# Kernel tuning notes

Measured on AMD Instinct MI355X. Metric: run time of the kernel, lower is better.

## Reference

```python
"""One layer of a hybrid autoregressive decoder trunk with parallel gated branches.

A single pre-norm mixer sub-layer per layer: RMSNorm -> one combined input projection whose
columns are partitioned among three parallel branches plus the branch gates:
  A) mLSTM matrix memory (xLSTM): causal short conv + SiLU on q/k, exponential input gate,
     sigmoid forget gate, running-max stabiliser, chunkwise-parallel form, per-head layer norm,
     sigmoid output gate o.
  B) Retention (RetNet): rotary on q/k, fixed multi-scale per-head decay, chunkwise-recurrent form,
     per-head group norm.
  C) Cross-attention (4 heads) into 256 memory tokens mem.
Each branch is multiplied by its own SiLU gate path (Mamba-style widening), projected to D_MODEL,
merged with per-channel sigmoid gates (one per branch) computed from the normalised input, then
one output projection and a residual add. A final RMSNorm is applied.

Inputs: x (BATCH, SEQ, D_MODEL) f32, mem (BATCH, 256, D_MODEL) f32, positions (BATCH, SEQ) int32,
plus per-layer parameters stacked along a leading DEPTH axis.
Output: (BATCH, SEQ, D_MODEL).
"""
import jax, jax.numpy as jnp
from jax import lax
import numpy as np

D_MODEL = 2048
BATCH = 8
SEQ = 4096
DEPTH = 1

MEM_TOKENS = 256

ML_HEADS = 6
ML_DQK = 128
ML_DV = 256
ML_CONV = 4
ML_CHUNK = 64
RET_HEADS = 6
RET_DQK = 128
RET_DV = 256
RET_CHUNK = 64
XA_HEADS = 4
XA_DH = 256

ROPE_BASE = 10000.0
EPS = 1e-6
N_BRANCH = 3

ML_QK = ML_HEADS * ML_DQK
ML_V = ML_HEADS * ML_DV
RET_QK = RET_HEADS * RET_DQK
RET_V = RET_HEADS * RET_DV
XA_W = XA_HEADS * XA_DH

IN_SIZES = (ML_QK, ML_QK, ML_V, ML_V, ML_V, ML_HEADS, ML_HEADS,
            RET_QK, RET_QK, RET_V, RET_V, XA_W, XA_W, N_BRANCH * D_MODEL)
N_IN = sum(IN_SIZES)


def rmsnorm(x, g):
    xf = x.astype(jnp.float32)
    y = xf * lax.rsqrt(jnp.mean(xf * xf, axis=-1, keepdims=True) + EPS)
    return (y * g.astype(jnp.float32)).astype(x.dtype)


def head_layernorm(t, g):
    B, S, H, D = t.shape
    tf = t.astype(jnp.float32)
    mu = jnp.mean(tf, axis=-1, keepdims=True)
    var = jnp.mean(jnp.square(tf - mu), axis=-1, keepdims=True)
    y = ((tf - mu) * lax.rsqrt(var + EPS)).reshape(B, S, H * D)
    return y * g.astype(jnp.float32)


def split_heads(t, n_heads):
    B, S, W = t.shape
    return t.reshape(B, S, n_heads, W // n_heads)


def rope(t, positions):
    half = t.shape[-1] // 2
    freqs = ROPE_BASE ** (-jnp.arange(half, dtype=jnp.float32) / half)
    ang = positions.astype(jnp.float32)[..., None] * freqs
    cos = jnp.cos(ang)[:, :, None, :]
    sin = jnp.sin(ang)[:, :, None, :]
    tf = t.astype(jnp.float32)
    t1, t2 = tf[..., :half], tf[..., half:]
    return jnp.concatenate([t1 * cos - t2 * sin, t1 * sin + t2 * cos], axis=-1)


def causal_dwconv(u, w, b):
    K = w.shape[0]
    S = u.shape[1]
    up = jnp.pad(u, ((0, 0), (K - 1, 0), (0, 0)))
    y = b
    for k in range(K):
        y = y + up[:, k:k + S] * w[k]
    return y


def to_chunks(t, L):
    B, S, H, D = t.shape
    return t.reshape(B, S // L, L, H, D).transpose(1, 0, 3, 2, 4)


def from_chunks(t):
    NC, B, H, L, D = t.shape
    return t.transpose(1, 0, 3, 2, 4).reshape(B, NC * L, H, D)


def mlstm_chunkwise(q, k, v, i_pre, f_pre):
    """Stabilised mLSTM, chunkwise-parallel.
    q, k: (B, S, H, Dk); v: (B, S, H, Dv); i_pre, f_pre: (B, S, H). Returns (B, S, H, Dv) f32.
    State per head: C (Dk, Dv), n (Dk), m (scalar) with true C = exp(m) * C_stored.
    h_t = (C_t q_t) / max(|n_t . q_t|, 1), evaluated as stored-state ratio with bound exp(-m_t).
    """
    B, S, H, Dk = q.shape
    Dv = v.shape[-1]
    L = ML_CHUNK
    NC = S // L
    qc = to_chunks(q.astype(jnp.float32) * (Dk ** -0.5), L)
    kc = to_chunks(k.astype(jnp.float32), L)
    vc = to_chunks(v.astype(jnp.float32), L)
    ic = i_pre.astype(jnp.float32).reshape(B, NC, L, H).transpose(1, 0, 3, 2)
    lfc = jax.nn.log_sigmoid(f_pre.astype(jnp.float32)).reshape(B, NC, L, H).transpose(1, 0, 3, 2)
    causal = jnp.tril(jnp.ones((L, L), dtype=bool))

    def step(carry, xs):
        C, n, m = carry
        qb, kb, vb, ib, lfb = xs
        b = jnp.cumsum(lfb, axis=-1)
        g = b[..., -1]
        log_d = jnp.where(causal, b[..., :, None] - b[..., None, :] + ib[..., None, :], -jnp.inf)
        log_inter = b + m[..., None]
        m_row = jnp.maximum(log_inter, jnp.max(log_d, axis=-1))
        d = jnp.exp(log_d - m_row[..., None])
        s = jnp.einsum('bhld,bhsd->bhls', qb, kb) * d
        inter = jnp.exp(log_inter - m_row)
        num = jnp.einsum('bhls,bhsv->bhlv', s, vb) + inter[..., None] * jnp.einsum('bhld,bhdv->bhlv', qb, C)
        den = jnp.sum(s, axis=-1) + inter * jnp.einsum('bhld,bhd->bhl', qb, n)
        den = jnp.maximum(jnp.abs(den), jnp.exp(-m_row))
        h = num / den[..., None]
        log_w = g[..., None] - b + ib
        m_new = jnp.maximum(g + m, jnp.max(log_w, axis=-1))
        w = jnp.exp(log_w - m_new[..., None])
        decay = jnp.exp(g + m - m_new)
        kw = kb * w[..., None]
        C_new = decay[..., None, None] * C + jnp.einsum('bhsd,bhsv->bhdv', kw, vb)
        n_new = decay[..., None] * n + jnp.sum(kw, axis=2)
        return (C_new, n_new, m_new), h

    init = (jnp.zeros((B, H, Dk, Dv), jnp.float32),
            jnp.zeros((B, H, Dk), jnp.float32),
            jnp.zeros((B, H), jnp.float32))
    _, hc = lax.scan(step, init, (qc, kc, vc, ic, lfc))
    return from_chunks(hc)


def retention_chunkwise(q, k, v):
    """Multi-scale retention, chunkwise-recurrent.
    q, k: (B, S, H, Dk) (already rotated); v: (B, S, H, Dv). Returns (B, S, H, Dv) f32.
    o_t = sum_{s<=t} gamma_h^{t-s} (q_t . k_s) v_s with gamma_h = 1 - 2^{-5-h}.
    """
    B, S, H, Dk = q.shape
    Dv = v.shape[-1]
    L = RET_CHUNK
    log_gamma = jnp.asarray(np.log(1.0 - 2.0 ** (-5.0 - np.arange(H))), dtype=jnp.float32)
    pos = jnp.arange(L, dtype=jnp.float32)
    causal = jnp.tril(jnp.ones((L, L), dtype=bool))
    intra = jnp.where(causal, jnp.exp((pos[:, None] - pos[None, :]) * log_gamma[:, None, None]), 0.0)
    q_decay = jnp.exp((pos + 1.0) * log_gamma[:, None])
    k_decay = jnp.exp((L - 1.0 - pos) * log_gamma[:, None])
    chunk_decay = jnp.exp(L * log_gamma)
    qc = to_chunks(q.astype(jnp.float32), L)
    kc = to_chunks(k.astype(jnp.float32) * (Dk ** -0.5), L)
    vc = to_chunks(v.astype(jnp.float32), L)

    def step(R, xs):
        qb, kb, vb = xs
        s = jnp.einsum('bhld,bhsd->bhls', qb, kb) * intra
        o = jnp.einsum('bhls,bhsv->bhlv', s, vb) + q_decay[..., None] * jnp.einsum('bhld,bhdv->bhlv', qb, R)
        R_new = chunk_decay[:, None, None] * R + jnp.einsum('bhsd,bhsv->bhdv', kb * k_decay[..., None], vb)
        return R_new, o

    _, oc = lax.scan(step, jnp.zeros((B, H, Dk, Dv), jnp.float32), (qc, kc, vc))
    return from_chunks(oc)


def memory_cross_attention(q, mk, mv):
    B, S, H, D = q.shape
    scores = jnp.einsum('bshd,bmhd->bhsm', q.astype(jnp.float32), mk.astype(jnp.float32)) * (D ** -0.5)
    p = jax.nn.softmax(scores, axis=-1)
    o = jnp.einsum('bhsm,bmhd->bshd', p, mv.astype(jnp.float32))
    return o.reshape(B, S, H * D)


def setup_inputs(seed: int = 0) -> dict:
    key = jax.random.key(seed)
    ks = jax.random.split(key, 17)
    f32 = jnp.float32

    def nrm(k, shape, scale):
        return jax.random.normal(k, shape, f32) * scale

    x = nrm(ks[0], (BATCH, SEQ, D_MODEL), 1.0)
    mem = nrm(ks[1], (BATCH, MEM_TOKENS, D_MODEL), 1.0)
    positions = jnp.broadcast_to(jnp.arange(SEQ, dtype=jnp.int32), (BATCH, SEQ))
    ln_g = 1.0 + nrm(ks[2], (DEPTH, D_MODEL), 0.02)
    mem_ln_g = 1.0 + nrm(ks[3], (DEPTH, D_MODEL), 0.02)
    w_in = nrm(ks[4], (DEPTH, D_MODEL, N_IN), D_MODEL ** -0.5)
    f_off = sum(IN_SIZES[:6])
    b_in = nrm(ks[5], (DEPTH, N_IN), 0.01)
    b_in = b_in.at[:, f_off:f_off + ML_HEADS].add(jnp.linspace(3.0, 6.0, ML_HEADS, dtype=f32))
    conv_w = nrm(ks[6], (DEPTH, ML_CONV, 2 * ML_QK), ML_CONV ** -0.5)
    conv_b = nrm(ks[7], (DEPTH, 2 * ML_QK), 0.01)
    ml_hnorm_g = 1.0 + nrm(ks[8], (DEPTH, ML_V), 0.02)
    ret_hnorm_g = 1.0 + nrm(ks[9], (DEPTH, RET_V), 0.02)
    w_mem_kv = nrm(ks[10], (DEPTH, D_MODEL, 2 * XA_W), D_MODEL ** -0.5)
    w_br_ml = nrm(ks[11], (DEPTH, ML_V, D_MODEL), ML_V ** -0.5)
    w_br_ret = nrm(ks[12], (DEPTH, RET_V, D_MODEL), RET_V ** -0.5)
    w_br_xa = nrm(ks[13], (DEPTH, XA_W, D_MODEL), XA_W ** -0.5)
    w_out = nrm(ks[14], (DEPTH, D_MODEL, D_MODEL), D_MODEL ** -0.5)
    final_g = 1.0 + nrm(ks[15], (D_MODEL,), 0.02)
    return {"x": x, "mem": mem, "positions": positions, "ln_g": ln_g, "mem_ln_g": mem_ln_g,
            "w_in": w_in, "b_in": b_in, "conv_w": conv_w, "conv_b": conv_b,
            "ml_hnorm_g": ml_hnorm_g, "ret_hnorm_g": ret_hnorm_g, "w_mem_kv": w_mem_kv,
            "w_br_ml": w_br_ml, "w_br_ret": w_br_ret, "w_br_xa": w_br_xa, "w_out": w_out,
            "final_g": final_g}


def reference(x, mem, positions, ln_g, mem_ln_g, w_in, b_in, conv_w, conv_b, ml_hnorm_g,
              ret_hnorm_g, w_mem_kv, w_br_ml, w_br_ret, w_br_xa, w_out, final_g):
    B, S, _ = x.shape
    split_at = np.cumsum(IN_SIZES)[:-1].tolist()
    for layer in range(DEPTH):
        h = rmsnorm(x, ln_g[layer])
        proj = h @ w_in[layer] + b_in[layer]
        (ml_q, ml_k, ml_v, ml_o, ml_z, ml_i, ml_f,
         rt_q, rt_k, rt_v, rt_z, xa_q, xa_z, gate_pre) = jnp.split(proj, split_at, axis=-1)

        qk = jax.nn.silu(causal_dwconv(jnp.concatenate([ml_q, ml_k], axis=-1), conv_w[layer], conv_b[layer]))
        ml_qc, ml_kc = jnp.split(qk, 2, axis=-1)
        ml_h = mlstm_chunkwise(split_heads(ml_qc, ML_HEADS), split_heads(ml_kc, ML_HEADS),
                               split_heads(ml_v, ML_HEADS), ml_i, ml_f)
        ml_out = (head_layernorm(ml_h, ml_hnorm_g[layer]) * jax.nn.sigmoid(ml_o.astype(jnp.float32))
                  * jax.nn.silu(ml_z.astype(jnp.float32))).astype(x.dtype)

        rq = rope(split_heads(rt_q, RET_HEADS), positions)
        rk = rope(split_heads(rt_k, RET_HEADS), positions)
        rt_h = retention_chunkwise(rq, rk, split_heads(rt_v, RET_HEADS))
        rt_out = (head_layernorm(rt_h, ret_hnorm_g[layer])
                  * jax.nn.silu(rt_z.astype(jnp.float32))).astype(x.dtype)

        mn = rmsnorm(mem, mem_ln_g[layer])
        mk, mv = jnp.split(mn @ w_mem_kv[layer], 2, axis=-1)
        xa_h = memory_cross_attention(split_heads(xa_q, XA_HEADS), split_heads(mk, XA_HEADS),
                                      split_heads(mv, XA_HEADS))
        xa_out = (xa_h * jax.nn.silu(xa_z.astype(jnp.float32))).astype(x.dtype)

        gates = jax.nn.sigmoid(gate_pre).reshape(B, S, N_BRANCH, D_MODEL)
        merged = (gates[:, :, 0] * (ml_out @ w_br_ml[layer])
                  + gates[:, :, 1] * (rt_out @ w_br_ret[layer])
                  + gates[:, :, 2] * (xa_out @ w_br_xa[layer]))
        x = x + merged @ w_out[layer]
    return rmsnorm(x, final_g)
```

## Files before the change

### kernel.hip

```cpp
#include <hip/hip_runtime.h>
#include <hip/hip_cooperative_groups.h>
#include <cstdint>
#include <cstdio>
namespace cg = cooperative_groups;

#define LAS __attribute__((address_space(3)))
typedef unsigned short bf16_t;
typedef short bf16x8 __attribute__((ext_vector_type(8)));
typedef short s16x4 __attribute__((ext_vector_type(4)));
typedef float f32x4 __attribute__((ext_vector_type(4)));
typedef float f32x2 __attribute__((ext_vector_type(2)));
typedef unsigned u32x4 __attribute__((ext_vector_type(4)));
typedef unsigned u32x2 __attribute__((ext_vector_type(2)));
typedef int i32x4 __attribute__((ext_vector_type(4)));
typedef int i32x8 __attribute__((ext_vector_type(8)));
#define DI __device__ __forceinline__

constexpr int T = 32768, DM = 2048, SEQ = 4096, NB = 8;
constexpr int N_IN = 18956, NPAD = 19200;
constexpr int NT_P1 = 51;
constexpr int PN_GATE = 51;
constexpr int PN_KV = 75;
constexpr float EPS = 1e-6f;
constexpr int LDS_BYTES = 156 * 1024;
// ... 8 lines not shown
constexpr size_t WS_GDEC = WS_GS + 5 * GS_ARR * 4;
constexpr size_t WS_RV = WS_GDEC + 48 * 64 * 4;
constexpr size_t WS_WIN = WS_RV + 16384;
constexpr size_t WS_WKV = WS_WIN + (size_t)NPAD * DM * 2;
constexpr size_t WS_WML = WS_WKV + (size_t)2048 * 2048 * 2;
constexpr size_t WS_WRET = WS_WML + (size_t)2048 * 1536 * 2;
constexpr size_t WS_WXA = WS_WRET + (size_t)2048 * 1536 * 2;
constexpr size_t WS_WOUT = WS_WXA + (size_t)2048 * 1024 * 2;
constexpr size_t WS_MKV = WS_WOUT + (size_t)2048 * 2048 * 2;
constexpr size_t WS_BIG = WS_MKV + (size_t)2048 * 2048 * 2;
constexpr size_t SZ15 = (size_t)T * 1536 * 2, SZ10 = (size_t)T * 1024 * 2;
constexpr size_t SZ20 = (size_t)T * 2048 * 2;
constexpr size_t WS_V1 = WS_BIG, WS_QK2 = WS_V1 + SZ15, WS_V2 = WS_QK2 + SZ15;
constexpr size_t WS_O1 = WS_V2 + SZ15, WS_Q3 = WS_O1 + SZ15;
constexpr size_t WS_Z1 = WS_Q3 + SZ10, WS_Z2 = WS_Z1 + SZ15, WS_Z3 = WS_Z2 + SZ15;
constexpr size_t WS_QK1 = WS_Z3 + SZ10;
constexpr size_t WS_H8 = WS_QK1 + SZ20;
constexpr size_t WS_END = WS_H8 + (size_t)T * DM;
constexpr size_t WS_G0 = WS_QK1, WS_G12 = WS_V1, WS_MERGED = WS_O1;
static_assert(2 * SZ20 <= 3 * SZ15 && SZ20 <= SZ15 + SZ10, "overlays");
constexpr size_t DO_H = 0, DO_MN = (size_t)T * DM * 2, DO_QKC = DO_MN + (size_t)2048 * 2048 * 2;
constexpr size_t DO_WG8 = DO_QKC + (size_t)T * 1536 * 2;
constexpr size_t DO_WO8 = DO_WG8 + (size_t)6144 * 2048;
constexpr size_t DO_WX8 = DO_WO8 + (size_t)3584 * 2048;
static_assert(DO_WX8 + (size_t)2048 * 1024 <= (size_t)T * DM * 4, "d_out scratch");
constexpr size_t DO_XA8 = DO_H;

struct Params {
    const float* x; const float* mem; const int* pos; const float* ln_g; const float* mem_ln_g; const float* w_in; const float* b_in;
    const float* conv_w; const float* conv_b; const float* ml_g; const float* ret_g; const float* w_kv; const float* w_ml; const float* w_ret;
    const float* w_xa; const float* w_out; const float* fin_g; float* out; unsigned char* ws;
};

typedef __bf16 bf16v2_t __attribute__((ext_vector_type(2)));
DI unsigned cvt_pk_bf16(float lo, float hi) { const f32x2 v = {lo, hi}; const bf16v2_t r = __builtin_convertvector(v, bf16v2_t); return __builtin_bit_cast(unsigned, r); }
DI float bf2f(unsigned short b) { return __uint_as_float((unsigned)b << 16); }
DI float bflo(unsigned u) { return __uint_as_float(u << 16); }
DI float bfhi(unsigned u) { return __uint_as_float(u & 0xffff0000u); }
DI float sigmoidf_(float v) { return __builtin_amdgcn_rcpf(1.0f + __builtin_amdgcn_exp2f(-1.4426950408889634f * v)); }
DI float siluf_(float v) { return v * __builtin_amdgcn_rcpf(1.0f + __builtin_amdgcn_exp2f(-1.4426950408889634f * v)); }
#define LBAR() do { asm volatile("s_waitcnt lgkmcnt(0)" ::: "memory"); __builtin_amdgcn_s_barrier(); asm volatile("" ::: "memory"); } while (0)
DI float wave_sum(float v) { for (int o = 32; o > 0; o >>= 1) v += __shfl_xor(v, o); return v; }
DI s16x4 tr_read(unsigned lds_addr) { s16x4 r; asm volatile("ds_read_b64_tr_b16 %0, %1\n\ts_waitcnt lgkmcnt(0)" : "=&v"(r) : "v"(lds_addr) : "memory"); return r; }
DI void tr_read8(s16x4 (&o)[8], unsigned a0, unsigned a1, unsigned a2, unsigned a3, unsigned a4, unsigned a5, unsigned a6, unsigned a7) {
    asm volatile("ds_read_b64_tr_b16 %0, %8\n\tds_read_b64_tr_b16 %1, %9\n\tds_read_b64_tr_b16 %2, %10\n\tds_read_b64_tr_b16 %3, %11\n\tds_read_b64_tr_b16 %4, %12\n\tds_read_b64_tr_b16 %5, %13\n\tds_read_b64_tr_b16 %6, %14\n\tds_read_b64_tr_b16 %7, %15\n\ts_waitcnt lgkmcnt(0)"
                 : "=&v"(o[0]), "=&v"(o[1]), "=&v"(o[2]), "=&v"(o[3]), "=&v"(o[4]), "=&v"(o[5]), "=&v"(o[6]), "=&v"(o[7])
                 : "v"(a0), "v"(a1), "v"(a2), "v"(a3), "v"(a4), "v"(a5), "v"(a6), "v"(a7) : "memory");
}
DI int opaque_tid() { int t = threadIdx.x; asm volatile("" : "+v"(t)); return t; }
#define MFMA16(a, b, c) __builtin_amdgcn_mfma_f32_16x16x32_bf16((a), (b), (c), 0, 0, 0)

namespace pg8 {
constexpr int BM = 256, BK = 64, HALF = 128, HTB = HALF * BK * 2, STAGE_BYTES = 8 * HTB, NXCD = 8, WGM = 8;
DI int lds_byte(int r, int c) { const int st = (r >> 4) * 2 + (c >> 5), rr = r & 15, cc = c & 31, ob = rr * 64 + cc * 2; return st * 1024 + (ob ^ (((ob >> 9) & 1) << 5)); }
DI void stage_rc(int b, int& R, int& C) { const int st = b / 1024, sb = b % 1024, swz = sb ^ (((sb >> 9) & 1) << 5); R = (st >> 1) * 16 + swz / 64; C = (st & 1) * 32 + (swz % 64) / 2; }
DI int perm32(int rho) { const int n = rho >> 4, i = rho & 15; return 8 * (i >> 2) + 4 * n + (i & 3); }
struct Unit { int pm, pn; };
struct Gemm { const bf16_t* A; const bf16_t* Bt; int K; int ntile = 0; int sca = 0x7F7F7F7F; };
struct Order {
    int nM, nN, nwg, G, c, pn_off, extra, pm0x, pn0x, skip_lo, skip_n, skip2_lo, skip2_n;
    DI void init(int nM_, int nN_, int G_, int c_, int pn_off_, int extra_ = 0, int pm0x_ = 0, int pn0x_ = 0) { nM = nM_; nN = nN_; nwg = nM * nN; G = G_; c = c_; pn_off = pn_off_; extra = extra_; pm0x = pm0x_; pn0x = pn0x_; skip_lo = 0; skip_n = 0; skip2_lo = 0; skip2_n = 0; }
    DI bool next(int i, Unit& u) const {
        long L = (long)i * G + c;
        if (L < nwg) {
            int wgid = (int)L; { const int q = nwg / NXCD, r = nwg % NXCD, xcd = wgid % NXCD, off = wgid / NXCD; wgid = (xcd < r ? xcd * (q + 1) : r * (q + 1) + (xcd - r) * q) + off; }
            const int nig = WGM * nN, gid = wgid / nig, fm = gid * WGM, gsz = (nM - fm) < WGM ? (nM - fm) : WGM;
            u.pm = fm + ((wgid % nig) % gsz); u.pn = pn_off + (wgid % nig) / gsz; if (skip_n && u.pn >= skip_lo) u.pn += skip_n; if (skip2_n && u.pn >= skip2_lo) u.pn += skip2_n; return true;
        }
        L -= nwg; if (L >= extra) return false;
        u.pm = pm0x + (int)(L >> 3); u.pn = pn0x + (int)(L & 7); return true;
    }
};

template <bool FP8 = false, class Epi>
DI void gemm_phase(LAS unsigned char* lds, const Gemm g, const Order& S, const Epi& E) {
    const int tid = opaque_tid(), wid = __builtin_amdgcn_readfirstlane(tid >> 6), lane = tid & 63, wr = wid >> 2, wc = wid & 3, fr = lane & 15, fq = lane >> 4;
    const int K = g.K, nt = g.ntile ? g.ntile : K / BK;
    unsigned voffA[2], voffB[2];
#pragma unroll
    for (int i = 0; i < 2; ++i) { int R, C; stage_rc(tid * 16 + i * 8192, R, C); const int Rb = (R & ~31) + perm32(R & 31);
        voffA[i] = (unsigned)(R * K + C) * 2u; voffB[i] = (unsigned)(Rb * K + C) * 2u; }
    const size_t kstep = (size_t)(BK * 2);
    const size_t hstep = (size_t)HALF * K * 2;
    const size_t tstep = 2 * hstep;
    const unsigned ldsw = (unsigned)wid * 1024u;
    const int aoff = lds_byte(wr * 64 + fr, fq * 8), boff = lds_byte(wc * 32 + fr, fq * 8);
#define PG8_SA(b, h) (((b) * 2 + (h)) * HTB)
#define PG8_SB(b, h) ((4 + (b) * 2 + (h)) * HTB)
#define PG8_STAGE(bufoff, gbase, voff) do { _Pragma("unroll") for (int _i = 0; _i < 2; ++_i) \
        __builtin_amdgcn_global_load_lds((const unsigned*)((const char*)(gbase) + (voff)[_i]), (LAS unsigned*)(lds + (bufoff) + ldsw + _i * 8192), 16, 0, 0); } while (0)
#define PG8_LD16(off) (*(const LAS i32x4*)(lds + (off)))
#define PG8_LDA(dst, b, h) do { if constexpr (FP8) { _Pragma("unroll") for (int m = 0; m < 4; ++m) dst##8[m] = __builtin_shufflevector(PG8_LD16(PG8_SA(b, h) + aoff + m * 2048), PG8_LD16(PG8_SA(b, h) + aoff + m * 2048 + 1024), 0, 1, 2, 3, 4, 5, 6, 7); } \
        else { _Pragma("unroll") for (int m = 0; m < 4; ++m) _Pragma("unroll") for (int k = 0; k < 2; ++k) dst[m][k] = *(const LAS bf16x8*)(lds + PG8_SA(b, h) + aoff + m * 2048 + k * 1024); } } while (0)
#define PG8_LDB(dst, b, h) do { if constexpr (FP8) { _Pragma("unroll") for (int n = 0; n < 2; ++n) dst##8[n] = __builtin_shufflevector(PG8_LD16(PG8_SB(b, h) + boff + n * 2048), PG8_LD16(PG8_SB(b, h) + boff + n * 2048 + 1024), 0, 1, 2, 3, 4, 5, 6, 7); } \
        else { _Pragma("unroll") for (int n = 0; n < 2; ++n) _Pragma("unroll") for (int k = 0; k < 2; ++k) dst[n][k] = *(const LAS bf16x8*)(lds + PG8_SB(b, h) + boff + n * 2048 + k * 1024); } } while (0)
#define PG8_MMA(ai, bj, At, Bt) do { __builtin_amdgcn_s_setprio(1); \
        if constexpr (FP8) { _Pragma("unroll") for (int m = 0; m < 4; ++m) _Pragma("unroll") for (int n = 0; n < 2; ++n) \
            asm volatile("v_mfma_scale_f32_16x16x128_f8f6f4 %0, %1, %2, %0, %3, %4 op_sel_hi:[0,0,0]" : "+v"(acc[ai][bj][m][n]) : "v"(Bt##8[n]), "v"(At##8[m]), "v"(sc_w), "v"(sc_1)); } \
        else { _Pragma("unroll") for (int m = 0; m < 4; ++m) _Pragma("unroll") for (int n = 0; n < 2; ++n) _Pragma("unroll") for (int k = 0; k < 2; ++k) \
            acc[ai][bj][m][n] = __builtin_amdgcn_mfma_f32_16x16x32_bf16(Bt[n][k], At[m][k], acc[ai][bj][m][n], 0, 0, 0); } \
        __builtin_amdgcn_s_setprio(0); } while (0)
#define PG8_WAIT_V(n) asm volatile("s_waitcnt vmcnt(" #n ")" ::: "memory")
#define PG8_WAIT_L(n) asm volatile("s_waitcnt lgkmcnt(" #n ")" ::: "memory")
#define PG8_BAR __builtin_amdgcn_s_barrier()
#define PG8_SCHED __builtin_amdgcn_sched_barrier(0)
    Unit cur, nxt; int ui = 0;
    if (!S.next(0, cur)) return;
    f32x4 acc[2][2][4][2];
#pragma unroll
    for (int a = 0; a < 2; ++a)
#pragma unroll
        for (int b = 0; b < 2; ++b)
#pragma unroll
            for (int m = 0; m < 4; ++m)
#pragma unroll
                for (int n = 0; n < 2; ++n) acc[a][b][m][n] = (f32x4){0.f, 0.f, 0.f, 0.f};
    bf16x8 At[4][2], B0[2][2], B1[2][2];
    const int sc_w = 0x79797979, sc_1 = g.sca;
    i32x8 At8[4], B08[2], B18[2];
    const char* cA = (const char*)g.A + (size_t)cur.pm * tstep; const char* cB = (const char*)g.Bt + (size_t)cur.pn * tstep;
    PG8_STAGE(PG8_SB(0, 0), cB, voffB); PG8_STAGE(PG8_SB(0, 1), cB + hstep, voffB); PG8_STAGE(PG8_SA(0, 0), cA, voffA); PG8_STAGE(PG8_SA(0, 1), cA + hstep, voffA);
// ... 30 lines not shown
                for (int m = 0; m < 4; ++m)
#pragma unroll
                    for (int n = 0; n < 2; ++n) acc[a][b][m][n] = (f32x4){0.f, 0.f, 0.f, 0.f};
        cur = nxt; cA = nA; cB = nB; ++ui;
        if (wr == 1) PG8_BAR;
    }
    PG8_WAIT_V(0);
    PG8_BAR;
#undef PG8_SA
#undef PG8_SB
#undef PG8_STAGE
#undef PG8_LDA
#undef PG8_LD16
#undef PG8_LDB
#undef PG8_MMA
#undef PG8_WAIT_V
#undef PG8_WAIT_L
#undef PG8_BAR
#undef PG8_SCHED
}
typedef f32x4 Acc[2][2][4][2];

struct EpiProj {
    unsigned char* ws; const float* bias; int shift_lo, shift;
    DI void operator()(const Acc& acc, const Unit& u, int wr, int wc, int fr, int fq) const {
        int row0 = u.pm * BM + wr * 64 + fr; const int pn = u.pn >= shift_lo ? u.pn + shift : u.pn;
        bf16_t* base; int ldc, ct; const float* bp = bias + pn * BM;
        if (u.pm >= 128) { base = (bf16_t*)(ws + WS_MKV); ldc = 2048; ct = pn - PN_KV; row0 -= T; bp = nullptr; }
        else if (pn < 6) { base = (bf16_t*)(ws + WS_QK1); ldc = 1536; ct = pn; }
        else if (pn < 12) { base = (bf16_t*)(ws + WS_V1); ldc = 1536; ct = pn - 6; }
        else if (pn < 18) { base = (bf16_t*)(ws + WS_QK2); ldc = 1536; ct = pn - 12; }
        else if (pn < 24) { base = (bf16_t*)(ws + WS_V2); ldc = 1536; ct = pn - 18; }
        else if (pn < 30) { base = (bf16_t*)(ws + WS_O1); ldc = 1536; ct = pn - 24; }
        else if (pn < 34) { base = (bf16_t*)(ws + WS_Q3); ldc = 1024; ct = pn - 30; }
        else if (pn < 40) { base = (bf16_t*)(ws + WS_Z1); ldc = 1536; ct = pn - 34; }
        else if (pn < 46) { base = (bf16_t*)(ws + WS_Z2); ldc = 1536; ct = pn - 40; }
        else if (pn < 50) { base = (bf16_t*)(ws + WS_Z3); ldc = 1024; ct = pn - 46; }
        else {
            if (wc == 0 && fq < 2) {
                float* IFp = (float*)(ws + WS_IF);
                const f32x4 b0 = *(const f32x4*)(bp + 8 * fq), b1 = *(const f32x4*)(bp + 8 * fq + 4);
#pragma unroll
                for (int ai = 0; ai < 2; ++ai)
#pragma unroll
                    for (int m = 0; m < 4; ++m) { float* rp = IFp + (size_t)(row0 + ai * HALF + m * 16) * 16 + 8 * fq;
                        *(f32x4*)rp = acc[ai][0][m][0] + b0; *(f32x4*)(rp + 4) = acc[ai][0][m][1] + b1; }
            }
            return;
        }
        const int col0 = ct * BM + wc * 32 + 8 * fq, bc0 = wc * 32 + 8 * fq;
        f32x4 bv[2][2];
#pragma unroll
        for (int bj = 0; bj < 2; ++bj)
#pragma unroll
            for (int n = 0; n < 2; ++n) bv[bj][n] = bp ? *(const f32x4*)(bp + bc0 + bj * HALF + 4 * n) : (f32x4){0.f, 0.f, 0.f, 0.f};
#pragma unroll
        for (int ai = 0; ai < 2; ++ai)
#pragma unroll
            for (int m = 0; m < 4; ++m) { bf16_t* rowp = base + (size_t)(row0 + ai * HALF + m * 16) * ldc + col0;
#pragma unroll
                for (int bj = 0; bj < 2; ++bj) { const f32x4 v0 = acc[ai][bj][m][0] + bv[bj][0], v1 = acc[ai][bj][m][1] + bv[bj][1];
                    u32x4 w; w.x = cvt_pk_bf16(v0[0], v0[1]); w.y = cvt_pk_bf16(v0[2], v0[3]); w.z = cvt_pk_bf16(v1[0], v1[1]); w.w = cvt_pk_bf16(v1[2], v1[3]);
                    *(u32x4*)(rowp + bj * HALF) = w; } }
    }
};
struct EpiGate {
    unsigned char* ws; const float* bias;
    DI void operator()(const Acc& acc, const Unit& u, int wr, int wc, int fr, int fq) const {
        const int row0 = u.pm * BM + wr * 64 + fr; const float* bp = bias + (PN_GATE + u.pn) * BM + wc * 32 + 8 * fq;
        const int ct = u.pn, gi = ct >> 3; bf16_t* G = (bf16_t*)(ws + (gi == 0 ? WS_G0 : WS_G12 + (size_t)(gi - 1) * SZ20));
        const int col0 = (ct & 7) * BM + wc * 32 + 8 * fq;
        f32x4 bv[2][2];
#pragma unroll
        for (int bj = 0; bj < 2; ++bj)
#pragma unroll
            for (int n = 0; n < 2; ++n) bv[bj][n] = *(const f32x4*)(bp + bj * HALF + 4 * n);
#pragma unroll
        for (int ai = 0; ai < 2; ++ai)
#pragma unroll
            for (int m = 0; m < 4; ++m) { bf16_t* rowp = G + (size_t)(row0 + ai * HALF + m * 16) * 2048 + col0;
#pragma unroll
                for (int bj = 0; bj < 2; ++bj) { f32x4 v0 = acc[ai][bj][m][0] + bv[bj][0], v1 = acc[ai][bj][m][1] + bv[bj][1];
#pragma unroll
                    for (int e = 0; e < 4; ++e) { v0[e] = sigmoidf_(v0[e]); v1[e] = sigmoidf_(v1[e]); }
                    u32x4 w; w.x = cvt_pk_bf16(v0[0], v0[1]); w.y = cvt_pk_bf16(v0[2], v0[3]); w.z = cvt_pk_bf16(v1[0], v1[1]); w.w = cvt_pk_bf16(v1[2], v1[3]);
                    *(u32x4*)(rowp + bj * HALF) = w; } }
    }
};
struct EpiMerge {
    bf16_t* merged; const bf16_t* G; int gi;
    DI void operator()(const Acc& acc, const Unit& u, int wr, int wc, int fr, int fq) const {
        const int row0 = u.pm * BM + wr * 64 + fr, col0 = u.pn * BM + wc * 32 + 8 * fq;
#pragma unroll
        for (int ai = 0; ai < 2; ++ai)
#pragma unroll
            for (int m = 0; m < 4; ++m) { const size_t r = (size_t)(row0 + ai * HALF + m * 16);
#pragma unroll
                for (int bj = 0; bj < 2; ++bj) {
                    const u32x4 gv = *(const u32x4*)(G + r * 2048 + col0 + bj * HALF);
                    bf16_t* mp = merged + r * 2048 + col0 + bj * HALF;
                    const f32x4 a0 = acc[ai][bj][m][0], a1 = acc[ai][bj][m][1];
                    float o[8] = {a0[0] * bflo(gv.x), a0[1] * bfhi(gv.x), a0[2] * bflo(gv.y), a0[3] * bfhi(gv.y), a1[0] * bflo(gv.z), a1[1] * bfhi(gv.z), a1[2] * bflo(gv.w), a1[3] * bfhi(gv.w)};
                    if (gi > 0) { const u32x4 pv = __builtin_nontemporal_load((const u32x4*)mp);
                        o[0] += bflo(pv.x); o[1] += bfhi(pv.x); o[2] += bflo(pv.y); o[3] += bfhi(pv.y); o[4] += bflo(pv.z); o[5] += bfhi(pv.z); o[6] += bflo(pv.w); o[7] += bfhi(pv.w); }
                    u32x4 w; w.x = cvt_pk_bf16(o[0], o[1]); w.y = cvt_pk_bf16(o[2], o[3]); w.z = cvt_pk_bf16(o[4], o[5]); w.w = cvt_pk_bf16(o[6], o[7]);
// ... 9 lines not shown
#pragma unroll
            for (int m = 0; m < 4; ++m) { bf16_t* rowp = D + (size_t)(row0 + ai * HALF + m * 16) * 2048 + col0;
#pragma unroll
                for (int bj = 0; bj < 2; ++bj) { const f32x4 v0 = acc[ai][bj][m][0], v1 = acc[ai][bj][m][1];
                    u32x4 w; w.x = cvt_pk_bf16(v0[0], v0[1]); w.y = cvt_pk_bf16(v0[2], v0[3]); w.z = cvt_pk_bf16(v1[0], v1[1]); w.w = cvt_pk_bf16(v1[2], v1[3]);
                    *(u32x4*)(rowp + bj * HALF) = w; } }
    }
};
}

DI int src_col_of(int n) {
    if (n < 3072) return n;
    if (n < 4608) return n - 3072 + 6156;
    if (n < 6144) return n - 4608 + 7692;
    if (n < 7680) return n - 6144 + 3072;
    if (n < 8704) return n - 7680 + 10764;
    if (n < 10240) return n - 8704 + 4608;
    if (n < 11776) return n - 10240 + 9228;
    if (n < 12800) return n - 11776 + 11788;
    if (n < 12812) return n - 12800 + 6144;
    if (n < 13056) return -1;
    return n - 13056 + 12812;
}
struct TpItem { const float* W; bf16_t* WT; unsigned char* W8; int Nsrc, K, n0, k0, remap, n8; };
DI bool tp_decode(const Params& P, int it, TpItem& t) {
    constexpr int I_IN = 300 * 8, I_KV = 32 * 8, I_ML = 32 * 6, I_RET = 32 * 6, I_XA = 32 * 4, I_OUT = 32 * 8;
    unsigned char* ws = P.ws; int r = it; t.remap = 0; t.W8 = nullptr; t.n8 = 0;
    if (r < I_IN) { t.W = P.w_in; t.WT = (bf16_t*)(ws + WS_WIN); t.Nsrc = N_IN; t.K = 2048; t.n0 = (r >> 3) * 64; t.k0 = (r & 7) * 256; t.remap = 1;
        if (t.n0 >= 6144 && t.n0 < 8704) { t.W8 = (unsigned char*)P.out + DO_WO8; t.n8 = t.n0 - 6144; }
        else if (t.n0 >= 11776 && t.n0 < 12800) { t.W8 = (unsigned char*)P.out + DO_WO8; t.n8 = t.n0 - 11776 + 2560; }
        else if (t.n0 >= 13056) { t.W8 = (unsigned char*)P.out + DO_WG8; t.n8 = t.n0 - 13056; }
        return true; } r -= I_IN;
    if (r < I_KV) { t.W = P.w_kv; t.WT = (bf16_t*)(ws + WS_WKV); t.Nsrc = 2048; t.K = 2048; t.n0 = (r >> 3) * 64; t.k0 = (r & 7) * 256; return true; } r -= I_KV;
    if (r < I_ML) { t.W = P.w_ml; t.WT = (bf16_t*)(ws + WS_WML); t.Nsrc = 2048; t.K = 1536; t.n0 = (r / 6) * 64; t.k0 = (r % 6) * 256; return true; } r -= I_ML;
    if (r < I_RET) { t.W = P.w_ret; t.WT = (bf16_t*)(ws + WS_WRET); t.Nsrc = 2048; t.K = 1536; t.n0 = (r / 6) * 64; t.k0 = (r % 6) * 256; return true; } r -= I_RET;
    if (r < I_XA) { t.W = P.w_xa; t.WT = (bf16_t*)(ws + WS_WXA); t.Nsrc = 2048; t.K = 1024; t.n0 = (r >> 2) * 64; t.k0 = (r & 3) * 256; t.W8 = (unsigned char*)P.out + DO_WX8; t.n8 = t.n0; return true; } r -= I_XA;
    if (r < I_OUT) { t.W = P.w_out; t.WT = (bf16_t*)(ws + WS_WOUT); t.Nsrc = 2048; t.K = 2048; t.n0 = (r >> 3) * 64; t.k0 = (r & 7) * 256; return true; }
    return false;
}
DI void tp_load(const TpItem& t, int tid, f32x4 (&v)[8]) {
    const int nq = tid & 15, kk0 = tid >> 4; const int src = t.remap ? src_col_of(t.n0 + 4 * nq) : (t.n0 + 4 * nq);
#pragma unroll
    for (int i = 0; i < 8; ++i) v[i] = src >= 0 ? *(const f32x4*)(t.W + (size_t)(t.k0 + kk0 + 32 * i) * t.Nsrc + src) : (f32x4){0.f, 0.f, 0.f, 0.f};
}
DI void p0_transposes(const Params& P, LAS unsigned char* lds) {
    const int tid = opaque_tid(), G = gridDim.x, bx = blockIdx.x, nq = tid & 15, kk0 = tid >> 4;
    LAS bf16_t* tile = (LAS bf16_t*)lds;
    TpItem cur, nxt; f32x4 v[8];
    int it = bx; bool have = tp_decode(P, it, cur);
    if (have) tp_load(cur, tid, v);
    while (have) {
        if (cur.W8) {
#pragma unroll
            for (int i = 0; i < 8; ++i) { const int kk = kk0 + 32 * i; unsigned q = 0u;
                q = __builtin_amdgcn_cvt_pk_fp8_f32(v[i][0] * 64.f, v[i][1] * 64.f, q, false); q = __builtin_amdgcn_cvt_pk_fp8_f32(v[i][2] * 64.f, v[i][3] * 64.f, q, true);
#pragma unroll
                for (int e = 0; e < 4; ++e) *(LAS unsigned char*)(lds + (4 * nq + e) * 272 + kk) = (unsigned char)(q >> (8 * e)); }
        } else {
#pragma unroll
            for (int i = 0; i < 8; ++i) { const int kk = kk0 + 32 * i;
#pragma unroll
                for (int e = 0; e < 4; ++e) tile[(4 * nq + e) * 264 + kk] = (bf16_t)(cvt_pk_bf16(v[i][e], 0.f) & 0xffffu); }
        }
        __syncthreads();
        it += G; const bool hn = tp_decode(P, it, nxt);
        if (hn) tp_load(nxt, tid, v);
        if (cur.W8) {
#pragma unroll
            for (int j = 0; j < 2; ++j) { const int p = tid + 512 * j, n2 = p >> 4, kq = p & 15; const u32x4 tv = *(const LAS u32x4*)(lds + n2 * 272 + kq * 16); *(u32x4*)(cur.W8 + (size_t)(cur.n8 + n2) * cur.K + cur.k0 + 16 * kq) = tv; }
        } else {
#pragma unroll
            for (int j = 0; j < 4; ++j) { const int p = tid + 512 * j, n2 = p >> 5, kq = p & 31; const u32x4 tv = *(const LAS u32x4*)(lds + n2 * 528 + kq * 16); *(u32x4*)(cur.WT + (size_t)(cur.n0 + n2) * cur.K + cur.k0 + 8 * kq) = tv; }
        }
        __syncthreads();
        cur = nxt; have = hn;
    }
}
DI void rms_row(const float* xr, const float* g, bf16_t* o, unsigned char* o8, int lane) {
    f32x4 v[8]; float s = 0.f;
#pragma unroll
    for (int i = 0; i < 8; ++i) { v[i] = *(const f32x4*)(xr + 4 * (lane + 64 * i)); s += v[i][0] * v[i][0] + v[i][1] * v[i][1] + v[i][2] * v[i][2] + v[i][3] * v[i][3]; }
    s = wave_sum(s); const float sc = rsqrtf(s * (1.0f / 2048.0f) + EPS);
#pragma unroll
    for (int i = 0; i < 8; ++i) { const f32x4 gg = *(const f32x4*)(g + 4 * (lane + 64 * i)); const f32x4 y = v[i] * sc * gg;
        u32x2 w; w.x = cvt_pk_bf16(y[0], y[1]); w.y = cvt_pk_bf16(y[2], y[3]); *(u32x2*)(o + 4 * (lane + 64 * i)) = w;
        if (o8) { unsigned q = 0u; q = __builtin_amdgcn_cvt_pk_fp8_f32(y[0], y[1], q, false); q = __builtin_amdgcn_cvt_pk_fp8_f32(y[2], y[3], q, true); *(unsigned*)(o8 + 4 * (lane + 64 * i)) = q; } }
}
DI void p0_prologue(const Params& P, LAS unsigned char* lds) {
    const int tid = opaque_tid(), lane = tid & 63, wave = tid >> 6, G = gridDim.x, bx = blockIdx.x;
    unsigned char* ws = P.ws;
    if (bx == 0 && tid < 64) ((unsigned*)(ws + WS_CTL))[tid] = 0u;
    if (bx == 0) for (int i = tid; i < 3456; i += 512) ((unsigned*)(ws + WS_BAR))[i] = 0u;
    for (int i = bx * 512 + tid; i < T; i += G * 512) ((float*)(ws + WS_SS))[i] = 0.f;
    for (int i = bx * 512 + tid; i < NPAD; i += G * 512) { const int s = src_col_of(i); ((float*)(ws + WS_BIAS))[i] = s >= 0 ? P.b_in[s] : 0.f; }
    bf16_t* H = (bf16_t*)((unsigned char*)P.out + DO_H);
    for (int r = bx * 8 + wave; r < T + 2048; r += G * 8) {
        if (r < T) rms_row(P.x + (size_t)r * DM, P.ln_g, H + (size_t)r * DM, ws + WS_H8 + (size_t)r * DM, lane);
        else rms_row(P.mem + (size_t)(r - T) * DM, P.mem_ln_g, H + (size_t)r * DM, nullptr, lane);
    }
    p0_transposes(P, lds);
}

DI float logsigmoidf_(float v) { return fminf(v, 0.f) - log1pf(expf(-fabsf(v))); }
DI void p2_gates_wg(const Params& P, int bh, LAS unsigned char* lds) {
    const int tid = opaque_tid(), lane = tid & 63, wave = tid >> 6;
    unsigned char* ws = P.ws; const int b = bh / 6, h = bh % 6;
    const float* IFp = (const float*)(ws + WS_IF) + (size_t)b * SEQ * 16;
    float* A1 = (float*)(ws + WS_GS) + (size_t)bh * SEQ; float* IB = A1 + GS_ARR; float* INTER = IB + GS_ARR; float* EDEN = INTER + GS_ARR; float* W = EDEN + GS_ARR;
    float* DEC = (float*)(ws + WS_GDEC) + bh * 64;
// ... 434 lines not shown
            __builtin_amdgcn_fence(__ATOMIC_ACQUIRE, "agent");
            asm volatile("s_waitcnt vmcnt(0)" ::: "memory");
        }
    }
    __syncthreads();
}

__global__ void __launch_bounds__(512) fwd_megakernel(Params P) {
    extern __shared__ __attribute__((aligned(16))) unsigned char smem[];
    LAS unsigned char* lds = (LAS unsigned char*)smem;
    cg::grid_group grid = cg::this_grid();
    unsigned char* ws = P.ws;
    const int G = gridDim.x, bx = blockIdx.x, tid = threadIdx.x;
    bf16_t* H = (bf16_t*)((unsigned char*)P.out + DO_H);

    if (tid < 4) ((LAS unsigned*)(lds + LDS_BYTES - 32))[tid] = 0u;
    __syncthreads();
#ifndef NO_P0
    p0_prologue(P, lds);
#endif
    grid.sync();
    const XcdBarrier xb = xcd_barrier_post((unsigned*)(ws + WS_BAR), (volatile LAS unsigned*)(lds + LDS_BYTES - 32));
    {
        { pg8::Gemm g{H, (const bf16_t*)(ws + WS_WIN), 2048}; pg8::Order S; S.init(128, NT_P1 - 14, G, bx, 0, 64, 128, PN_KV); S.skip_lo = 24; S.skip_n = 10; S.skip2_lo = 46; S.skip2_n = 4;
          pg8::EpiProj E{ws, (const float*)(ws + WS_BIAS), 1 << 20, 0};
          pg8::gemm_phase(lds, g, S, E); }
        { pg8::Gemm g{(const bf16_t*)(ws + WS_H8), (const bf16_t*)((unsigned char*)P.out + DO_WO8 - (size_t)24 * 256 * 2048), 1024}; pg8::Order S; S.init(128, 14, G, bx, 24);
          pg8::EpiProj E{ws, (const float*)(ws + WS_BIAS), 34, 12};
          pg8::gemm_phase<true>(lds, g, S, E); }
    }
    xcd_barrier(xb);
#ifndef NO_P2
    p2_prep(P, lds);
#endif
    xcd_barrier(xb);
    {
#ifndef NO_SCAN
        for (int it = bx; it < 96; it += G) scan_item(P, lds, it);
#endif
        if (bx >= 96 && G > 96) {
            pg8::Gemm g{(const bf16_t*)(ws + WS_H8), (const bf16_t*)((unsigned char*)P.out + DO_WG8), 1024}; pg8::Order S; S.init(128, 8, G - 96, bx - 96, 0);
            pg8::EpiGate E{ws, (const float*)(ws + WS_BIAS)};
            pg8::gemm_phase<true>(lds, g, S, E);
        }
        LAS unsigned* slot = (LAS unsigned*)(lds + LDS_BYTES - 16);
        for (;;) {
            if (tid == 0) *slot = atomicAdd((unsigned*)(ws + WS_CTL), 1u);
            __syncthreads();
            const unsigned u = *slot;
            __syncthreads();
            if (u >= 512u) break;
#ifndef NO_ATTN
            attn_unit(P, lds, (int)u);
#endif
        }
    }
    xcd_barrier(xb);
#ifndef NO_P2
    p3b_gate(P);
#endif
    xcd_barrier(xb);
    {
        pg8::Gemm g{(const bf16_t*)(ws + WS_H8), (const bf16_t*)((unsigned char*)P.out + DO_WG8), 1024}; pg8::Order S; S.init(128, 16, G, bx, 8);
        pg8::EpiGate E{ws, (const float*)(ws + WS_BIAS)};
        pg8::gemm_phase<true>(lds, g, S, E);
    }
    xcd_barrier(xb);
    {
        pg8::Order S; S.init(128, 8, G, bx, 0);
        { pg8::Gemm g{(const bf16_t*)(ws + WS_Z1), (const bf16_t*)(ws + WS_WML), 1536}; pg8::EpiMerge E{(bf16_t*)(ws + WS_MERGED), (const bf16_t*)(ws + WS_G0), 0}; pg8::gemm_phase(lds, g, S, E); }
        { pg8::Gemm g{(const bf16_t*)(ws + WS_Z2), (const bf16_t*)(ws + WS_WRET), 1536}; pg8::EpiMerge E{(bf16_t*)(ws + WS_MERGED), (const bf16_t*)(ws + WS_G12), 1}; pg8::gemm_phase(lds, g, S, E); }
        { pg8::Gemm g{(const bf16_t*)((unsigned char*)P.out + DO_XA8), (const bf16_t*)((unsigned char*)P.out + DO_WX8), 512, 0, 0x7B7B7B7B}; pg8::EpiMerge E{(bf16_t*)(ws + WS_MERGED), (const bf16_t*)(ws + WS_G12 + SZ20), 2}; pg8::gemm_phase<true>(lds, g, S, E); }
    }
    xcd_barrier(xb);
    {
        pg8::Gemm g{(const bf16_t*)(ws + WS_MERGED), (const bf16_t*)(ws + WS_WOUT), 2048}; pg8::Order S; S.init(128, 8, G, bx, 0);
        pg8::EpiOut E{(bf16_t*)(ws + WS_G0)};
        pg8::gemm_phase(lds, g, S, E);
    }
    xcd_barrier(xb);
    {
        const bf16_t* D = (const bf16_t*)(ws + WS_G0); const int lane = tid & 63, wave = tid >> 6;
        f32x4 gg[8];
#pragma unroll
        for (int i = 0; i < 8; ++i) gg[i] = *(const f32x4*)(P.fin_g + 4 * (lane + 64 * i));
        for (int row = bx * 16 + wave * 2; row < T; row += G * 16) {
            const float* x0 = P.x + (size_t)row * 2048; const float* x1 = x0 + 2048; const bf16_t* d0 = D + (size_t)row * 2048; const bf16_t* d1 = d0 + 2048;
            float* o0 = P.out + (size_t)row * 2048; float* o1 = o0 + 2048;
            f32x4 a[8], b[8]; u32x2 da[8], db[8];
#pragma unroll
            for (int i = 0; i < 8; ++i) { a[i] = *(const f32x4*)(x0 + 4 * (lane + 64 * i)); b[i] = *(const f32x4*)(x1 + 4 * (lane + 64 * i)); da[i] = *(const u32x2*)(d0 + 4 * (lane + 64 * i)); db[i] = *(const u32x2*)(d1 + 4 * (lane + 64 * i)); }
            float s0 = 0.f, s1 = 0.f;
#pragma unroll
            for (int i = 0; i < 8; ++i) {
                a[i] += (f32x4){bflo(da[i].x), bfhi(da[i].x), bflo(da[i].y), bfhi(da[i].y)}; b[i] += (f32x4){bflo(db[i].x), bfhi(db[i].x), bflo(db[i].y), bfhi(db[i].y)};
// ... 31 lines not shown
```

Baseline: 3.255 ms.

## Switch input-projection and gate GEMMs from FP8 to INT8 MFMA, widen low-precision range

Replaces the FP8 scaled MFMA path for the normalised-input projection and branch-gate GEMMs with an INT8 i32 MFMA path. Activations and weights are quantised with fixed scales, and the integer accumulators are dequantised in the epilogues. The 8-bit projection range is widened to cover more input-projection column tiles (20 instead of 14), moving them off the bf16 GEMM. Fixed-scale int8 quantisation with clamping risks accuracy loss or saturation for inputs outside the assumed range.

```diff
diff --git a/kernel.hip b/kernel.hip
--- a/kernel.hip
+++ b/kernel.hip
@@ -54,7 +54,7 @@
 constexpr size_t DO_H = 0, DO_MN = (size_t)T * DM * 2, DO_QKC = DO_MN + (size_t)2048 * 2048 * 2;
 constexpr size_t DO_WG8 = DO_QKC + (size_t)T * 1536 * 2;
 constexpr size_t DO_WO8 = DO_WG8 + (size_t)6144 * 2048;
-constexpr size_t DO_WX8 = DO_WO8 + (size_t)3584 * 2048;
+constexpr size_t DO_WX8 = DO_WO8 + (size_t)5120 * 2048;
 static_assert(DO_WX8 + (size_t)2048 * 1024 <= (size_t)T * DM * 4, "d_out scratch");
 constexpr size_t DO_XA8 = DO_H;
 
@@ -79,6 +79,15 @@
                  : "=&v"(o[0]), "=&v"(o[1]), "=&v"(o[2]), "=&v"(o[3]), "=&v"(o[4]), "=&v"(o[5]), "=&v"(o[6]), "=&v"(o[7])
                  : "v"(a0), "v"(a1), "v"(a2), "v"(a3), "v"(a4), "v"(a5), "v"(a6), "v"(a7) : "memory");
 }
+DI unsigned pack_i8x4(float a, float b, float c, float d, float s) {
+    const int i0 = (int)rintf(fminf(fmaxf(a * s, -127.f), 127.f)), i1 = (int)rintf(fminf(fmaxf(b * s, -127.f), 127.f)), i2 = (int)rintf(fminf(fmaxf(c * s, -127.f), 127.f)), i3 = (int)rintf(fminf(fmaxf(d * s, -127.f), 127.f));
+    return (unsigned)(i0 & 255) | ((unsigned)(i1 & 255) << 8) | ((unsigned)(i2 & 255) << 16) | ((unsigned)i3 << 24);
+}
+DI f32x4 deq_acc(f32x4 a, float qs) {
+    if (qs == 0.f) return a;
+    f32x4 r; r[0] = (float)__float_as_int(a[0]) * qs; r[1] = (float)__float_as_int(a[1]) * qs; r[2] = (float)__float_as_int(a[2]) * qs; r[3] = (float)__float_as_int(a[3]) * qs; return r;
+}
+constexpr float H8_SCALE = 16.f, W8_SCALE = 1024.f, Q8_DEQ = 1.0f / (16.f * 1024.f);
 DI int opaque_tid() { int t = threadIdx.x; asm volatile("" : "+v"(t)); return t; }
 #define MFMA16(a, b, c) __builtin_amdgcn_mfma_f32_16x16x32_bf16((a), (b), (c), 0, 0, 0)
 
@@ -104,8 +113,9 @@
     }
 };
 
-template <bool FP8 = false, class Epi>
+template <int MODE = 0, class Epi>
 DI void gemm_phase(LAS unsigned char* lds, const Gemm g, const Order& S, const Epi& E) {
+    constexpr bool FP8 = (MODE == 1);
     const int tid = opaque_tid(), wid = __builtin_amdgcn_readfirstlane(tid >> 6), lane = tid & 63, wr = wid >> 2, wc = wid & 3, fr = lane & 15, fq = lane >> 4;
     const int K = g.K, nt = g.ntile ? g.ntile : K / BK;
     unsigned voffA[2], voffB[2];
@@ -129,6 +139,8 @@
 #define PG8_MMA(ai, bj, At, Bt) do { __builtin_amdgcn_s_setprio(1); \
         if constexpr (FP8) { _Pragma("unroll") for (int m = 0; m < 4; ++m) _Pragma("unroll") for (int n = 0; n < 2; ++n) \
             asm volatile("v_mfma_scale_f32_16x16x128_f8f6f4 %0, %1, %2, %0, %3, %4 op_sel_hi:[0,0,0]" : "+v"(acc[ai][bj][m][n]) : "v"(Bt##8[n]), "v"(At##8[m]), "v"(sc_w), "v"(sc_1)); } \
+        else if constexpr (MODE == 2) { _Pragma("unroll") for (int m = 0; m < 4; ++m) _Pragma("unroll") for (int n = 0; n < 2; ++n) _Pragma("unroll") for (int k = 0; k < 2; ++k) \
+            acc[ai][bj][m][n] = __builtin_bit_cast(f32x4, __builtin_amdgcn_mfma_i32_16x16x64_i8(__builtin_bit_cast(i32x4, Bt[n][k]), __builtin_bit_cast(i32x4, At[m][k]), __builtin_bit_cast(i32x4, acc[ai][bj][m][n]), 0, 0, 0)); } \
         else { _Pragma("unroll") for (int m = 0; m < 4; ++m) _Pragma("unroll") for (int n = 0; n < 2; ++n) _Pragma("unroll") for (int k = 0; k < 2; ++k) \
             acc[ai][bj][m][n] = __builtin_amdgcn_mfma_f32_16x16x32_bf16(Bt[n][k], At[m][k], acc[ai][bj][m][n], 0, 0, 0); } \
         __builtin_amdgcn_s_setprio(0); } while (0)
@@ -205,7 +217,7 @@
 typedef f32x4 Acc[2][2][4][2];
 
 struct EpiProj {
-    unsigned char* ws; const float* bias; int shift_lo, shift;
+    unsigned char* ws; const float* bias; int shift_lo, shift; float qs;
     DI void operator()(const Acc& acc, const Unit& u, int wr, int wc, int fr, int fq) const {
         int row0 = u.pm * BM + wr * 64 + fr; const int pn = u.pn >= shift_lo ? u.pn + shift : u.pn;
         bf16_t* base; int ldc, ct; const float* bp = bias + pn * BM;
@@ -242,13 +254,13 @@
 #pragma unroll
             for (int m = 0; m < 4; ++m) { bf16_t* rowp = base + (size_t)(row0 + ai * HALF + m * 16) * ldc + col0;
 #pragma unroll
-                for (int bj = 0; bj < 2; ++bj) { const f32x4 v0 = acc[ai][bj][m][0] + bv[bj][0], v1 = acc[ai][bj][m][1] + bv[bj][1];
+                for (int bj = 0; bj < 2; ++bj) { const f32x4 v0 = deq_acc(acc[ai][bj][m][0], qs) + bv[bj][0], v1 = deq_acc(acc[ai][bj][m][1], qs) + bv[bj][1];
                     u32x4 w; w.x = cvt_pk_bf16(v0[0], v0[1]); w.y = cvt_pk_bf16(v0[2], v0[3]); w.z = cvt_pk_bf16(v1[0], v1[1]); w.w = cvt_pk_bf16(v1[2], v1[3]);
                     *(u32x4*)(rowp + bj * HALF) = w; } }
     }
 };
 struct EpiGate {
-    unsigned char* ws; const float* bias;
+    unsigned char* ws; const float* bias; float qs;
     DI void operator()(const Acc& acc, const Unit& u, int wr, int wc, int fr, int fq) const {
         const int row0 = u.pm * BM + wr * 64 + fr; const float* bp = bias + (PN_GATE + u.pn) * BM + wc * 32 + 8 * fq;
         const int ct = u.pn, gi = ct >> 3; bf16_t* G = (bf16_t*)(ws + (gi == 0 ? WS_G0 : WS_G12 + (size_t)(gi - 1) * SZ20));
@@ -263,7 +275,7 @@
 #pragma unroll
             for (int m = 0; m < 4; ++m) { bf16_t* rowp = G + (size_t)(row0 + ai * HALF + m * 16) * 2048 + col0;
 #pragma unroll
-                for (int bj = 0; bj < 2; ++bj) { f32x4 v0 = acc[ai][bj][m][0] + bv[bj][0], v1 = acc[ai][bj][m][1] + bv[bj][1];
+                for (int bj = 0; bj < 2; ++bj) { f32x4 v0 = deq_acc(acc[ai][bj][m][0], qs) + bv[bj][0], v1 = deq_acc(acc[ai][bj][m][1], qs) + bv[bj][1];
 #pragma unroll
                     for (int e = 0; e < 4; ++e) { v0[e] = sigmoidf_(v0[e]); v1[e] = sigmoidf_(v1[e]); }
                     u32x4 w; w.x = cvt_pk_bf16(v0[0], v0[1]); w.y = cvt_pk_bf16(v0[2], v0[3]); w.z = cvt_pk_bf16(v1[0], v1[1]); w.w = cvt_pk_bf16(v1[2], v1[3]);
@@ -319,19 +331,19 @@
     if (n < 13056) return -1;
     return n - 13056 + 12812;
 }
-struct TpItem { const float* W; bf16_t* WT; unsigned char* W8; int Nsrc, K, n0, k0, remap, n8; };
+struct TpItem { const float* W; bf16_t* WT; unsigned char* W8; int Nsrc, K, n0, k0, remap, n8, m8; };
 DI bool tp_decode(const Params& P, int it, TpItem& t) {
     constexpr int I_IN = 300 * 8, I_KV = 32 * 8, I_ML = 32 * 6, I_RET = 32 * 6, I_XA = 32 * 4, I_OUT = 32 * 8;
-    unsigned char* ws = P.ws; int r = it; t.remap = 0; t.W8 = nullptr; t.n8 = 0;
+    unsigned char* ws = P.ws; int r = it; t.remap = 0; t.W8 = nullptr; t.n8 = 0; t.m8 = 2;
     if (r < I_IN) { t.W = P.w_in; t.WT = (bf16_t*)(ws + WS_WIN); t.Nsrc = N_IN; t.K = 2048; t.n0 = (r >> 3) * 64; t.k0 = (r & 7) * 256; t.remap = 1;
-        if (t.n0 >= 6144 && t.n0 < 8704) { t.W8 = (unsigned char*)P.out + DO_WO8; t.n8 = t.n0 - 6144; }
-        else if (t.n0 >= 11776 && t.n0 < 12800) { t.W8 = (unsigned char*)P.out + DO_WO8; t.n8 = t.n0 - 11776 + 2560; }
+        if (t.n0 >= 6144 && t.n0 < 10240) { t.W8 = (unsigned char*)P.out + DO_WO8; t.n8 = t.n0 - 6144; }
+        else if (t.n0 >= 11776 && t.n0 < 12800) { t.W8 = (unsigned char*)P.out + DO_WO8; t.n8 = t.n0 - 11776 + 4096; }
         else if (t.n0 >= 13056) { t.W8 = (unsigned char*)P.out + DO_WG8; t.n8 = t.n0 - 13056; }
         return true; } r -= I_IN;
     if (r < I_KV) { t.W = P.w_kv; t.WT = (bf16_t*)(ws + WS_WKV); t.Nsrc = 2048; t.K = 2048; t.n0 = (r >> 3) * 64; t.k0 = (r & 7) * 256; return true; } r -= I_KV;
     if (r < I_ML) { t.W = P.w_ml; t.WT = (bf16_t*)(ws + WS_WML); t.Nsrc = 2048; t.K = 1536; t.n0 = (r / 6) * 64; t.k0 = (r % 6) * 256; return true; } r -= I_ML;
     if (r < I_RET) { t.W = P.w_ret; t.WT = (bf16_t*)(ws + WS_WRET); t.Nsrc = 2048; t.K = 1536; t.n0 = (r / 6) * 64; t.k0 = (r % 6) * 256; return true; } r -= I_RET;
-    if (r < I_XA) { t.W = P.w_xa; t.WT = (bf16_t*)(ws + WS_WXA); t.Nsrc = 2048; t.K = 1024; t.n0 = (r >> 2) * 64; t.k0 = (r & 3) * 256; t.W8 = (unsigned char*)P.out + DO_WX8; t.n8 = t.n0; return true; } r -= I_XA;
+    if (r < I_XA) { t.W = P.w_xa; t.WT = (bf16_t*)(ws + WS_WXA); t.Nsrc = 2048; t.K = 1024; t.n0 = (r >> 2) * 64; t.k0 = (r & 3) * 256; t.W8 = (unsigned char*)P.out + DO_WX8; t.n8 = t.n0; t.m8 = 1; return true; } r -= I_XA;
     if (r < I_OUT) { t.W = P.w_out; t.WT = (bf16_t*)(ws + WS_WOUT); t.Nsrc = 2048; t.K = 2048; t.n0 = (r >> 3) * 64; t.k0 = (r & 7) * 256; return true; }
     return false;
 }
@@ -350,7 +362,8 @@
         if (cur.W8) {
 #pragma unroll
             for (int i = 0; i < 8; ++i) { const int kk = kk0 + 32 * i; unsigned q = 0u;
-                q = __builtin_amdgcn_cvt_pk_fp8_f32(v[i][0] * 64.f, v[i][1] * 64.f, q, false); q = __builtin_amdgcn_cvt_pk_fp8_f32(v[i][2] * 64.f, v[i][3] * 64.f, q, true);
+                if (cur.m8 == 2) q = pack_i8x4(v[i][0], v[i][1], v[i][2], v[i][3], W8_SCALE);
+                else { q = __builtin_amdgcn_cvt_pk_fp8_f32(v[i][0] * 64.f, v[i][1] * 64.f, q, false); q = __builtin_amdgcn_cvt_pk_fp8_f32(v[i][2] * 64.f, v[i][3] * 64.f, q, true); }
 #pragma unroll
                 for (int e = 0; e < 4; ++e) *(LAS unsigned char*)(lds + (4 * nq + e) * 272 + kk) = (unsigned char)(q >> (8 * e)); }
         } else {
@@ -381,7 +394,7 @@
 #pragma unroll
     for (int i = 0; i < 8; ++i) { const f32x4 gg = *(const f32x4*)(g + 4 * (lane + 64 * i)); const f32x4 y = v[i] * sc * gg;
         u32x2 w; w.x = cvt_pk_bf16(y[0], y[1]); w.y = cvt_pk_bf16(y[2], y[3]); *(u32x2*)(o + 4 * (lane + 64 * i)) = w;
-        if (o8) { unsigned q = 0u; q = __builtin_amdgcn_cvt_pk_fp8_f32(y[0], y[1], q, false); q = __builtin_amdgcn_cvt_pk_fp8_f32(y[2], y[3], q, true); *(unsigned*)(o8 + 4 * (lane + 64 * i)) = q; } }
+        if (o8) *(unsigned*)(o8 + 4 * (lane + 64 * i)) = pack_i8x4(y[0], y[1], y[2], y[3], H8_SCALE); }
 }
 DI void p0_prologue(const Params& P, LAS unsigned char* lds) {
     const int tid = opaque_tid(), lane = tid & 63, wave = tid >> 6, G = gridDim.x, bx = blockIdx.x;
@@ -862,12 +875,12 @@
     grid.sync();
     const XcdBarrier xb = xcd_barrier_post((unsigned*)(ws + WS_BAR), (volatile LAS unsigned*)(lds + LDS_BYTES - 32));
     {
-        { pg8::Gemm g{H, (const bf16_t*)(ws + WS_WIN), 2048}; pg8::Order S; S.init(128, NT_P1 - 14, G, bx, 0, 64, 128, PN_KV); S.skip_lo = 24; S.skip_n = 10; S.skip2_lo = 46; S.skip2_n = 4;
-          pg8::EpiProj E{ws, (const float*)(ws + WS_BIAS), 1 << 20, 0};
+        { pg8::Gemm g{H, (const bf16_t*)(ws + WS_WIN), 2048}; pg8::Order S; S.init(128, NT_P1 - 20, G, bx, 0, 64, 128, PN_KV); S.skip_lo = 24; S.skip_n = 16; S.skip2_lo = 46; S.skip2_n = 4;
+          pg8::EpiProj E{ws, (const float*)(ws + WS_BIAS), 1 << 20, 0, 0.f};
           pg8::gemm_phase(lds, g, S, E); }
-        { pg8::Gemm g{(const bf16_t*)(ws + WS_H8), (const bf16_t*)((unsigned char*)P.out + DO_WO8 - (size_t)24 * 256 * 2048), 1024}; pg8::Order S; S.init(128, 14, G, bx, 24);
-          pg8::EpiProj E{ws, (const float*)(ws + WS_BIAS), 34, 12};
-          pg8::gemm_phase<true>(lds, g, S, E); }
+        { pg8::Gemm g{(const bf16_t*)(ws + WS_H8), (const bf16_t*)((unsigned char*)P.out + DO_WO8 - (size_t)24 * 256 * 2048), 1024}; pg8::Order S; S.init(128, 20, G, bx, 24);
+          pg8::EpiProj E{ws, (const float*)(ws + WS_BIAS), 40, 6, Q8_DEQ};
+          pg8::gemm_phase<2>(lds, g, S, E); }
     }
     xcd_barrier(xb);
 #ifndef NO_P2
@@ -880,8 +893,8 @@
 #endif
         if (bx >= 96 && G > 96) {
             pg8::Gemm g{(const bf16_t*)(ws + WS_H8), (const bf16_t*)((unsigned char*)P.out + DO_WG8), 1024}; pg8::Order S; S.init(128, 8, G - 96, bx - 96, 0);
-            pg8::EpiGate E{ws, (const float*)(ws + WS_BIAS)};
-            pg8::gemm_phase<true>(lds, g, S, E);
+            pg8::EpiGate E{ws, (const float*)(ws + WS_BIAS), Q8_DEQ};
+            pg8::gemm_phase<2>(lds, g, S, E);
         }
         LAS unsigned* slot = (LAS unsigned*)(lds + LDS_BYTES - 16);
         for (;;) {
@@ -902,15 +915,15 @@
     xcd_barrier(xb);
     {
         pg8::Gemm g{(const bf16_t*)(ws + WS_H8), (const bf16_t*)((unsigned char*)P.out + DO_WG8), 1024}; pg8::Order S; S.init(128, 16, G, bx, 8);
-        pg8::EpiGate E{ws, (const float*)(ws + WS_BIAS)};
-        pg8::gemm_phase<true>(lds, g, S, E);
+        pg8::EpiGate E{ws, (const float*)(ws + WS_BIAS), Q8_DEQ};
+        pg8::gemm_phase<2>(lds, g, S, E);
     }
     xcd_barrier(xb);
     {
         pg8::Order S; S.init(128, 8, G, bx, 0);
         { pg8::Gemm g{(const bf16_t*)(ws + WS_Z1), (const bf16_t*)(ws + WS_WML), 1536}; pg8::EpiMerge E{(bf16_t*)(ws + WS_MERGED), (const bf16_t*)(ws + WS_G0), 0}; pg8::gemm_phase(lds, g, S, E); }
         { pg8::Gemm g{(const bf16_t*)(ws + WS_Z2), (const bf16_t*)(ws + WS_WRET), 1536}; pg8::EpiMerge E{(bf16_t*)(ws + WS_MERGED), (const bf16_t*)(ws + WS_G12), 1}; pg8::gemm_phase(lds, g, S, E); }
-        { pg8::Gemm g{(const bf16_t*)((unsigned char*)P.out + DO_XA8), (const bf16_t*)((unsigned char*)P.out + DO_WX8), 512, 0, 0x7B7B7B7B}; pg8::EpiMerge E{(bf16_t*)(ws + WS_MERGED), (const bf16_t*)(ws + WS_G12 + SZ20), 2}; pg8::gemm_phase<true>(lds, g, S, E); }
+        { pg8::Gemm g{(const bf16_t*)((unsigned char*)P.out + DO_XA8), (const bf16_t*)((unsigned char*)P.out + DO_WX8), 512, 0, 0x7B7B7B7B}; pg8::EpiMerge E{(bf16_t*)(ws + WS_MERGED), (const bf16_t*)(ws + WS_G12 + SZ20), 2}; pg8::gemm_phase<1>(lds, g, S, E); }
     }
     xcd_barrier(xb);
     {
```

Result: faster. 3.182 ms (-2.3%).
